# Performance work log

Measured on AMD Instinct MI355X. Metric: run time of the kernel, lower is better.

The kernel has to match this reference:

```python
import math
import jax, jax.numpy as jnp
from jax import lax

D_MODEL = 1024
BATCH = 8
SEQ = 2048
DEPTH = 1
DEC_BATCH = 128
DEC_SEQ = 1

D_MIX = D_MODEL
C_CONV = D_MIX // 2
CONV_WIDTH = 31
DN_HEADS = 4
DN_DK = (D_MIX - C_CONV) // DN_HEADS
DN_DV = DN_DK
DN_QK = DN_HEADS * DN_DK
DN_V = DN_HEADS * DN_DV
QKV_COLS = 2 * DN_QK + DN_V
SHORT_CONV = 4
DN_CHUNK = 64
N_MEM = 256
MEM_HEADS = 4
MEM_HD = D_MODEL // MEM_HEADS
D_FF = -(-8 * D_MODEL // (3 * 256)) * 256

O_GLU_A = 0
O_GLU_B = C_CONV
O_QKV = 2 * C_CONV
O_Z = O_QKV + QKV_COLS
O_BETA = O_Z + DN_V
O_DECAY = O_BETA + DN_HEADS
IN_COLS = O_DECAY + DN_HEADS


def rms_norm(x, g, eps=1e-6):
    xf = x.astype(jnp.float32)
    y = xf * lax.rsqrt(jnp.mean(xf * xf, axis=-1, keepdims=True) + eps)
    return (y * g.astype(jnp.float32)).astype(x.dtype)


def layer_norm(x, g, b, eps=1e-5):
    xf = x.astype(jnp.float32)
    mu = jnp.mean(xf, axis=-1, keepdims=True)
    xc = xf - mu
    y = xc * lax.rsqrt(jnp.mean(xc * xc, axis=-1, keepdims=True) + eps)
    return (y * g.astype(jnp.float32) + b.astype(jnp.float32)).astype(x.dtype)


def l2_norm(x, eps=1e-6):
    return x * lax.rsqrt(jnp.sum(x * x, axis=-1, keepdims=True) + eps)


def causal_depthwise_conv(x, buf, w):
    xp = jnp.concatenate([buf.astype(x.dtype), x], axis=1)
    y = lax.conv_general_dilated(xp, w[:, None, :].astype(x.dtype), window_strides=(1,), padding='VALID',
                                 dimension_numbers=('NWC', 'WIO', 'NWC'), feature_group_count=x.shape[-1])
    return y, xp[:, xp.shape[1] - (w.shape[0] - 1):]


def gated_delta_chunked(q, k, v, g, beta, s0):
    bsz, seq = q.shape[0], q.shape[1]
    c = min(DN_CHUNK, seq)
    n = -(-seq // c)
    pad = n * c - seq
    if pad:
        padw = lambda t: jnp.pad(t, [(0, 0), (0, pad)] + [(0, 0)] * (t.ndim - 2))
        q, k, v, g, beta = padw(q), padw(k), padw(v), padw(g), padw(beta)

    def chunks(t):
        t = t.reshape((bsz, n, c) + t.shape[2:])
        return jnp.swapaxes(jnp.swapaxes(t, 0, 1), 2, 3)

    q, k, v, g, beta = chunks(q), chunks(k), chunks(v), chunks(g), chunks(beta)
    gc = jnp.cumsum(g, axis=-1)
    incl = jnp.tril(jnp.ones((c, c), dtype=bool))
    strict = jnp.tril(jnp.ones((c, c), dtype=bool), k=-1)
    decay = jnp.exp(jnp.where(incl, gc[..., :, None] - gc[..., None, :], -jnp.inf))
    kb = k * beta[..., None]
    lower = jnp.where(strict, jnp.einsum('nbhid,nbhjd->nbhij', kb, k) * decay, 0.0)
    a_mat = lower + jnp.eye(c, dtype=lower.dtype)
    u = lax.linalg.triangular_solve(a_mat, v * beta[..., None], left_side=True, lower=True, unit_diagonal=True)
    w = lax.linalg.triangular_solve(a_mat, kb * jnp.exp(gc)[..., None], left_side=True, lower=True,
                                    unit_diagonal=True)
    qk = jnp.where(incl, jnp.einsum('nbhid,nbhjd->nbhij', q, k) * decay, 0.0)

    def step(s, xs):
        q_i, k_i, u_i, w_i, g_i, qk_i = xs
        v_new = u_i - jnp.einsum('bhcd,bhde->bhce', w_i, s)
        o_i = (jnp.einsum('bhcd,bhde->bhce', q_i * jnp.exp(g_i)[..., None], s)
               + jnp.einsum('bhij,bhje->bhie', qk_i, v_new))
        g_last = g_i[..., -1]
        k_dec = k_i * jnp.exp(g_last[..., None] - g_i)[..., None]
        s = s * jnp.exp(g_last)[..., None, None] + jnp.einsum('bhcd,bhce->bhde', k_dec, v_new)
        return s, o_i

    s_fin, o = lax.scan(step, s0, (q, k, u, w, gc, qk))
    o = jnp.swapaxes(jnp.swapaxes(o, 2, 3), 0, 1).reshape(bsz, n * c, o.shape[2], o.shape[-1])[:, :seq]
    return o, s_fin


def parallel_mixer(h, conv_buf, sc_buf, s0, w_in, conv_w, conv_b, conv_ln_g, conv_ln_b, sc_w, a_log, dt_bias,
                   dn_norm, w_out):
    bsz, seq, _ = h.shape
    p = h @ w_in
    u = p[..., O_GLU_A:O_GLU_B] * jax.nn.sigmoid(p[..., O_GLU_B:O_QKV])
    c, new_conv_buf = causal_depthwise_conv(u, conv_buf, conv_w)
    c = jax.nn.silu(layer_norm(c + conv_b, conv_ln_g, conv_ln_b))
    qkv, new_sc_buf = causal_depthwise_conv(p[..., O_QKV:O_Z], sc_buf, sc_w)
    qkv = jax.nn.silu(qkv).astype(jnp.float32)
    q = l2_norm(qkv[..., :DN_QK].reshape(bsz, seq, DN_HEADS, DN_DK)) * (DN_DK ** -0.5)
    k = l2_norm(qkv[..., DN_QK:2 * DN_QK].reshape(bsz, seq, DN_HEADS, DN_DK))
    v = qkv[..., 2 * DN_QK:].reshape(bsz, seq, DN_HEADS, DN_DV)
    beta = jax.nn.sigmoid(p[..., O_BETA:O_DECAY].astype(jnp.float32))
    g = -jnp.exp(a_log.astype(jnp.float32)) * jax.nn.softplus(
        p[..., O_DECAY:IN_COLS].astype(jnp.float32) + dt_bias.astype(jnp.float32))
    o, s_new = gated_delta_chunked(q, k, v, g, beta, s0.astype(jnp.float32))
    z = p[..., O_Z:O_BETA].reshape(bsz, seq, DN_HEADS, DN_DV).astype(jnp.float32)
    o = rms_norm(o, dn_norm) * jax.nn.silu(z)
    d = o.reshape(bsz, seq, DN_V).astype(h.dtype)
    y = jnp.concatenate([c, d], axis=-1) @ w_out
    return y, new_conv_buf, new_sc_buf, s_new.astype(h.dtype)


def memory_kv(mem, norm_mem_kv, w_mk, w_mv):
    bsz, n_mem, _ = mem.shape
    m = rms_norm(mem, norm_mem_kv)
    k = (m @ w_mk).reshape(bsz, n_mem, MEM_HEADS, MEM_HD)
    v = (m @ w_mv).reshape(bsz, n_mem, MEM_HEADS, MEM_HD)
    return k, v


def memory_attend(h, mem_k, mem_v, w_mq, w_mo):
    bsz, seq, _ = h.shape
    q = (h @ w_mq).reshape(bsz, seq, MEM_HEADS, MEM_HD)
    s = jnp.einsum('blhd,bmhd->bhlm', q.astype(jnp.float32), mem_k.astype(jnp.float32)) * (MEM_HD ** -0.5)
    pr = jax.nn.softmax(s, axis=-1)
    o = jnp.einsum('bhlm,bmhd->blhd', pr, mem_v.astype(jnp.float32)).astype(h.dtype)
    return o.reshape(bsz, seq, MEM_HEADS * MEM_HD) @ w_mo


def swiglu(h, w_gate, w_up, w_down):
    return (jax.nn.silu(h @ w_gate) * (h @ w_up)) @ w_down


def decoder_layer(x, conv_buf, sc_buf, s0, mem_k, mem_v, norm_mix, w_in, conv_w, conv_b, conv_ln_g, conv_ln_b,
                  sc_w, a_log, dt_bias, dn_norm, w_out, norm_mem_q, w_mq, w_mo, norm_ffn, w_gate, w_up, w_down):
    y, conv_buf, sc_buf, s = parallel_mixer(rms_norm(x, norm_mix), conv_buf, sc_buf, s0, w_in, conv_w, conv_b,
                                            conv_ln_g, conv_ln_b, sc_w, a_log, dt_bias, dn_norm, w_out)
    x = x + y
    x = x + memory_attend(rms_norm(x, norm_mem_q), mem_k, mem_v, w_mq, w_mo)
    x = x + swiglu(rms_norm(x, norm_ffn), w_gate, w_up, w_down)
    return x, conv_buf, sc_buf, s


def setup_inputs(seed: int = 0) -> dict:
    key = jax.random.key(seed)
    ks = jax.random.split(key, 32)

    def nrm(k, shape, scale):
        return jax.random.normal(k, shape, jnp.float32) * scale

    def gain(k, shape):
        return 1.0 + 0.05 * jax.random.normal(k, shape, jnp.float32)

    dt = jnp.exp(jax.random.uniform(ks[10], (DEPTH, DN_HEADS), jnp.float32, math.log(1e-3), math.log(1e-1)))
    return {
        'x_prompt': nrm(ks[0], (BATCH, SEQ, D_MODEL), 1.0),
        'x_sample': nrm(ks[1], (DEC_BATCH, DEC_SEQ, D_MODEL), 1.0),
        'mem_prompt': nrm(ks[2], (BATCH, N_MEM, D_MODEL), 1.0),
        'cache_conv': nrm(ks[3], (DEPTH, DEC_BATCH, CONV_WIDTH - 1, C_CONV), 0.5),
        'state_short_conv': nrm(ks[4], (DEPTH, DEC_BATCH, SHORT_CONV - 1, QKV_COLS), 1.0),
        'state_delta': nrm(ks[5], (DEPTH, DEC_BATCH, DN_HEADS, DN_DK, DN_DV), 0.1),
        'cache_mem_k': nrm(ks[6], (DEPTH, DEC_BATCH, N_MEM, MEM_HEADS, MEM_HD), 1.0),
        'cache_mem_v': nrm(ks[7], (DEPTH, DEC_BATCH, N_MEM, MEM_HEADS, MEM_HD), 1.0),
        'norm_mix': gain(ks[8], (DEPTH, D_MODEL)),
        'w_in': nrm(ks[9], (DEPTH, D_MODEL, IN_COLS), D_MODEL ** -0.5),
        'conv_w': nrm(ks[11], (DEPTH, CONV_WIDTH, C_CONV), CONV_WIDTH ** -0.5),
        'conv_b': nrm(ks[12], (DEPTH, C_CONV), 0.02),
        'conv_ln_g': gain(ks[13], (DEPTH, C_CONV)),
        'conv_ln_b': nrm(ks[14], (DEPTH, C_CONV), 0.02),
        'sc_w': nrm(ks[15], (DEPTH, SHORT_CONV, QKV_COLS), SHORT_CONV ** -0.5),
        'a_log': jnp.log(jax.random.uniform(ks[16], (DEPTH, DN_HEADS), jnp.float32, 1.0, 16.0)),
        'dt_bias': dt + jnp.log(-jnp.expm1(-dt)),
        'dn_norm': gain(ks[17], (DEPTH, DN_DV)),
        'w_out': nrm(ks[18], (DEPTH, D_MIX, D_MODEL), D_MIX ** -0.5),
        'norm_mem_q': gain(ks[19], (DEPTH, D_MODEL)),
        'norm_mem_kv': gain(ks[20], (DEPTH, D_MODEL)),
        'w_mq': nrm(ks[21], (DEPTH, D_MODEL, MEM_HEADS * MEM_HD), D_MODEL ** -0.5),
        'w_mk': nrm(ks[22], (DEPTH, D_MODEL, MEM_HEADS * MEM_HD), D_MODEL ** -0.5),
        'w_mv': nrm(ks[23], (DEPTH, D_MODEL, MEM_HEADS * MEM_HD), D_MODEL ** -0.5),
        'w_mo': nrm(ks[24], (DEPTH, MEM_HEADS * MEM_HD, D_MODEL), (MEM_HEADS * MEM_HD) ** -0.5),
        'norm_ffn': gain(ks[25], (DEPTH, D_MODEL)),
        'w_gate': nrm(ks[26], (DEPTH, D_MODEL, D_FF), D_MODEL ** -0.5),
        'w_up': nrm(ks[27], (DEPTH, D_MODEL, D_FF), D_MODEL ** -0.5),
        'w_down': nrm(ks[28], (DEPTH, D_FF, D_MODEL), D_FF ** -0.5),
        'norm_f': gain(ks[29], (D_MODEL,)),
    }


def reference(x_prompt, x_sample, mem_prompt, cache_conv, state_short_conv, state_delta, cache_mem_k, cache_mem_v,
              norm_mix, w_in, conv_w, conv_b, conv_ln_g, conv_ln_b, sc_w, a_log, dt_bias, dn_norm, w_out,
              norm_mem_q, norm_mem_kv, w_mq, w_mk, w_mv, w_mo, norm_ffn, w_gate, w_up, w_down, norm_f):
    bp = x_prompt.shape[0]
    dt_ = x_prompt.dtype
    xp, xs = x_prompt, x_sample
    conv_p, sc_p, dl_p, mk_p, mv_p = [], [], [], [], []
    conv_s, sc_s, dl_s = [], [], []
    for l in range(DEPTH):
        lw = (norm_mix[l], w_in[l], conv_w[l], conv_b[l], conv_ln_g[l], conv_ln_b[l], sc_w[l], a_log[l],
              dt_bias[l], dn_norm[l], w_out[l], norm_mem_q[l], w_mq[l], w_mo[l], norm_ffn[l], w_gate[l],
              w_up[l], w_down[l])
        mk, mv = memory_kv(mem_prompt, norm_mem_kv[l], w_mk[l], w_mv[l])
        xp, cb, sb, st = decoder_layer(
            xp, jnp.zeros((bp, CONV_WIDTH - 1, C_CONV), dt_), jnp.zeros((bp, SHORT_CONV - 1, QKV_COLS), dt_),
            jnp.zeros((bp, DN_HEADS, DN_DK, DN_DV), dt_), mk, mv, *lw)
        conv_p.append(cb); sc_p.append(sb); dl_p.append(st); mk_p.append(mk); mv_p.append(mv)
        xs, cb, sb, st = decoder_layer(xs, cache_conv[l], state_short_conv[l], state_delta[l], cache_mem_k[l],
                                       cache_mem_v[l], *lw)
        conv_s.append(cb); sc_s.append(sb); dl_s.append(st)
    y_prompt = rms_norm(xp, norm_f)
    y_sample = rms_norm(xs, norm_f)
    return (y_prompt, y_sample, jnp.stack(conv_p), jnp.stack(sc_p), jnp.stack(dl_p), jnp.stack(mk_p),
            jnp.stack(mv_p), jnp.stack(conv_s), jnp.stack(sc_s), jnp.stack(dl_s))
```

## Files before the change

kernel.hip:

```cpp
#include <hip/hip_runtime.h>
#include <cstdio>
#include <cstdint>
#define MK_PER_PHASE 0
namespace pg8 {
#define PG8_LAS __attribute__((address_space(3)))
typedef unsigned short bf16_t;
typedef short bf16x8 __attribute__((ext_vector_type(8)));
typedef float f32x4 __attribute__((ext_vector_type(4)));
typedef unsigned u32x4 __attribute__((ext_vector_type(4)));
constexpr int BM = 256, BK = 64, HALF = 128, HTB = HALF * BK * 2  , STAGE_BYTES = 8 * HTB, NXCD = 8, WGM = 8;

__host__ __device__ __forceinline__ int lds_byte(int r, int c) { const int st = (r >> 4) * 2 + (c >> 5), rr = r & 15, cc = c & 31, ob = rr * 64 + cc * 2; return st * 1024 + (ob ^ (((ob >> 9) & 1) << 5)); }
__host__ __device__ __forceinline__ void stage_rc(int b, int& R, int& C) { const int st = b / 1024, sb = b % 1024, swz = sb ^ (((sb >> 9) & 1) << 5); R = (st >> 1) * 16 + swz / 64; C = (st & 1) * 32 + (swz % 64) / 2; }
__host__ __device__ __forceinline__ int perm32(int rho) { const int n = rho >> 4, i = rho & 15; return 8 * (i >> 2) + 4 * n + (i & 3); }

struct Unit { int pm, pn; };
struct Gemm { const bf16_t* A; const bf16_t* Bt; int M, N, K; };

struct StaticOrder {
    int nM, nN, nwg, G, c;
    __host__ __device__ __forceinline__ void init(int M, int N, int G_, int c_) { nM = M / BM; nN = N / BM; nwg = nM * nN; G = G_; c = c_; }
    __host__ __device__ __forceinline__ bool next(int i, Unit& u) const {
        const long L = (long)i * G + c; if (L >= nwg) return false;
        int wgid = (int)L; { const int q = nwg / NXCD, r = nwg % NXCD, xcd = wgid % NXCD, off = wgid / NXCD; wgid = (xcd < r ? xcd * (q + 1) : r * (q + 1) + (xcd - r) * q) + off; }
// ... 481 lines not shown
#pragma unroll
    for (int i = 0; i < 8; ++i) { LAS float* d = scr + (8 * i + (lane >> 3)) * 33 + (lane & 7) * 4; d[0] = v[i][0]; d[1] = v[i][1]; d[2] = v[i][2]; d[3] = v[i][3]; }
    LDS_WAIT(); asm volatile("" ::: "memory");
    const int c = lane & 7;
    float gv[8];
#pragma unroll
    for (int i = 0; i < 8; ++i) gv[i] = j.gain ? j.gain[j.k0 + 8 * c + i] : 1.f;
#pragma unroll
    for (int q = 0; q < 4; ++q) { const int n = (lane >> 3) + 8 * q; const LAS float* s = scr + (8 * c) * 33 + n;
        v4u o; o.x = pk2(s[0 * 33] * gv[0], s[1 * 33] * gv[1]); o.y = pk2(s[2 * 33] * gv[2], s[3 * 33] * gv[3]); o.z = pk2(s[4 * 33] * gv[4], s[5 * 33] * gv[5]); o.w = pk2(s[6 * 33] * gv[6], s[7 * 33] * gv[7]);
        *(GAS v4u*)(j.WT + (size_t)(j.r0 + n) * j.K + j.k0 + 8 * c) = o; }
    LDS_WAIT(); asm volatile("" ::: "memory");
}
__device__ __forceinline__ float softplusf_(float x) { return x > 20.f ? x : log1pf(__expf(x)); }

__device__ __forceinline__ void p0_prologue(const Args& A, Frame& F) {
    LAS float* scr = (LAS float*)(F.lds + RING_OFF + F.wave * 8448);
    const int gw = F.vcu * NWAVES + F.wave, NGW = F.G * NWAVES;
    unsigned char* ws = A.ws;
    const float* const pWMK = A.in[I_WMK]; const float* const pWMV = A.in[I_WMV]; const float* const pWG = A.in[I_WG]; const float* const pWU = A.in[I_WU];
    const float* const pXP = A.in[I_XP]; const float* const pXS = A.in[I_XS];
    constexpr int I_A = 96 * 16, I_B = 32 * 16, I_D = 64 * 16, I_F = 176 * 16, I_G = 32 * 44;
    constexpr int NITEMS = I_A + I_B + I_B + I_D + I_B + I_F + I_G;
    const float* const pWIN = A.in[I_WIN]; const float* const pWOUT = A.in[I_WOUT]; const float* const pWMQ = A.in[I_WMQ]; const float* const pWMO = A.in[I_WMO]; const float* const pWD = A.in[I_WD];
    const float* const pNMQ = A.in[I_NMQ]; const float* const pNFFN = A.in[I_NFFN];
#define TR_DECODE(J, IT) do { int r = (IT); \
        if (r < I_A) { const int nb = r % 96, kb = r / 96, j0 = 32 * nb; int src = j0; \
            if (j0 < 1024) { const int tile = j0 >> 8, local = j0 & 255; src = local < 128 ? 128 * tile + local : 512 + 128 * tile + (local - 128); } \
            J = TrJob{pWIN, nullptr, (bf16*)(ws + WS_WIN), INC, 64 * kb, src, DM, j0}; break; } r -= I_A; \
        if (r < I_B) { const int nb = r % 32, kb = r / 32; J = TrJob{pWOUT, nullptr, (bf16*)(ws + WS_WOUT), DM, 64 * kb, 32 * nb, DM, 32 * nb}; break; } r -= I_B; \
        if (r < I_B) { const int nb = r % 32, kb = r / 32; J = TrJob{pWMQ, pNMQ, (bf16*)(ws + WS_WMQ), DM, 64 * kb, 32 * nb, DM, 32 * nb}; break; } r -= I_B; \
        if (r < I_D) { const int nb = r % 64, kb = r / 64, j0 = 32 * nb; const bool isv = j0 >= 1024; \
            J = TrJob{isv ? pWMV : pWMK, nullptr, (bf16*)(ws + WS_WMKV), DM, 64 * kb, isv ? j0 - 1024 : j0, DM, j0}; break; } r -= I_D; \
        if (r < I_B) { const int nb = r % 32, kb = r / 32; J = TrJob{pWMO, nullptr, (bf16*)(ws + WS_WMO), DM, 64 * kb, 32 * nb, DM, 32 * nb}; break; } r -= I_B; \
        if (r < I_F) { const int nb = r % 176, kb = r / 176, j0 = 32 * nb, tile = j0 >> 8, local = j0 & 255; const bool up = local >= 128; \
            J = TrJob{up ? pWU : pWG, pNFFN, (bf16*)(ws + WS_WGU), DFF, 64 * kb, 128 * tile + (up ? local - 128 : local), DM, j0}; break; } r -= I_F; \
        { const int nb = r % 32, kb = r / 32; J = TrJob{pWD, nullptr, (bf16*)(ws + WS_WDN), DM, 64 * kb, 32 * nb, DFF, 32 * nb}; } } while (0)
    {
        TrJob jc, jn; f32x4 vc[8], vn[8];
        int it = gw;
        if (it < NITEMS) { TR_DECODE(jc, it); tr_load(jc, F.lane, vc); }
#pragma unroll 1
        for (; it < NITEMS; it += NGW) {
            const int itn = it + NGW;
            if (itn < NITEMS) { TR_DECODE(jn, itn); tr_load(jn, F.lane, vn); }
            tr_finish(jc, vc, scr, F.lane);
            jc = jn;
#pragma unroll
            for (int i = 0; i < 8; ++i) vc[i] = vn[i];
        }
    }
#undef TR_DECODE
    {
        bf16* H = (bf16*)(ws + WS_RB); float* BG = (float*)(ws + WS_BG);
        const float* win = A.in[I_WIN]; const float* gain = A.in[I_NMIX];
        float w8[4][4][8];
#pragma unroll
        for (int j = 0; j < 4; ++j)
#pragma unroll
            for (int i = 0; i < 4; ++i) { const int k = 256 * j + 4 * F.lane + i; const f32x4 a = *(const f32x4*)(win + (size_t)k * INC + 3072), b = *(const f32x4*)(win + (size_t)k * INC + 3076);
                w8[j][i][0] = a[0]; w8[j][i][1] = a[1]; w8[j][i][2] = a[2]; w8[j][i][3] = a[3]; w8[j][i][4] = b[0]; w8[j][i][5] = b[1]; w8[j][i][6] = b[2]; w8[j][i][7] = b[3]; }
        f32x4 gn[4];
#pragma unroll
        for (int j = 0; j < 4; ++j) gn[j] = *(const f32x4*)(gain + 256 * j + 4 * F.lane);
        const f32x4 alog4 = *(const f32x4*)A.in[I_ALOG], dtb4 = *(const f32x4*)A.in[I_DTB];
        const bool hi5 = (F.lane & 32) != 0, b4 = (F.lane & 16) != 0, b3 = (F.lane & 8) != 0; const int cidx = (hi5 ? 4 : 0) + (b4 ? 2 : 0) + (b3 ? 1 : 0), c3 = cidx & 3;
        const float myea = expf(c3 == 0 ? alog4[0] : c3 == 1 ? alog4[1] : c3 == 2 ? alog4[2] : alog4[3]);
// ... 81 lines not shown
#pragma unroll
    for (int tt = 0; tt < 8; ++tt) {
        float cur[8]; { const v4u x = *(const GAS v4u*)(PB + (size_t)(b * SEQ + t0 + tt) * PBLD + 512 + ch0); unpack8(x, cur); }
        float y[8]; float ss = 0.f;
#pragma unroll
        for (int i = 0; i < 8; ++i) { const float a = wsc[0][i] * win[0][i] + wsc[1][i] * win[1][i] + wsc[2][i] * win[2][i] + wsc[3][i] * cur[i]; y[i] = silu(a); ss += y[i] * y[i]; }
        if (p < 2) { ss = row16_sum(ss);
            const float sc = __builtin_amdgcn_rsqf(ss + 1e-6f) * (p == 0 ? 0.08838834764831845f : 1.f);
#pragma unroll
            for (int i = 0; i < 8; ++i) y[i] *= sc; }
        *(GAS v4u*)(QC + (size_t)(b * SEQ + t0 + tt) * QKVN + ch0) = pack8(y);
#pragma unroll
        for (int i = 0; i < 8; ++i) { win[0][i] = win[1][i]; win[1][i] = win[2][i]; win[2][i] = cur[i]; }
    }
}
__device__ __forceinline__ void conv_tile(const Args& A, Frame& F, int b, int tile) {
    const bf16* PB = (const bf16*)(A.ws + WS_RA); bf16* CD = (bf16*)(A.ws + WS_RB);
    int oz; asm volatile("v_mov_b32 %0, 0" : "=v"(oz));
    const int row0 = b * SEQ + tile * 64;
    LAS float* Y = (LAS float*)(F.lds + RING_OFF);
    if (F.wave < 4) {
        const unsigned rb = (unsigned)(b * SEQ + tile * 64);
#pragma unroll 1
        for (int pass = (A.pad & 8) ? 2 : 0; pass < 2; ++pass) {
            const int c = F.tid + 256 * pass + oz;
            float w[CW];
#pragma unroll
            for (int j = 0; j < CW; ++j) w[j] = A.in[I_CONVW][j * CC + c];
            const float bias = A.in[I_CONVB][c];
            float u[38]; float nx[8];
#pragma unroll
            for (int i = 0; i < 30; ++i) { const int tk = tile * 64 - 30 + i; const unsigned tkc = tk < 0 ? 0u : (unsigned)tk; const float vv = bf2f(PB[(unsigned)(b * SEQ + tkc) * (unsigned)PBLD + (unsigned)c]); u[i] = (tk >= 0) ? vv : 0.f; }
#pragma unroll
            for (int i = 0; i < 8; ++i) nx[i] = bf2f(PB[(rb + (unsigned)i) * (unsigned)PBLD + (unsigned)c]);
#pragma unroll 1
            for (int seg = 0; seg < 8; ++seg) {
#pragma unroll
                for (int i = 0; i < 8; ++i) u[30 + i] = nx[i];
                if (seg < 7) {
#pragma unroll
                    for (int i = 0; i < 8; ++i) nx[i] = bf2f(PB[(rb + (unsigned)(seg * 8 + 8 + i)) * (unsigned)PBLD + (unsigned)c]); }
#pragma unroll
                for (int t = 0; t < 8; ++t) { float a = bias;
#pragma unroll
                    for (int j = 0; j < CW; ++j) a += w[j] * u[t + j];
                    Y[(seg * 8 + t) * CC + c] = a; }
#pragma unroll
                for (int i = 0; i < 30; ++i) u[i] = u[i + 8];
            }
        }
    } else {
        const int t0 = tile * 64 + 16 * (F.wave - 4);
        _Pragma("unroll 1") for (int q = (A.pad & 32) ? 4 : 0; q < 4; ++q) short_conv_part(A, F, b, t0 + 8 * (q & 1), q >> 1, oz);
    }
    __syncthreads();
    if (F.wave < 4) {
        const int ch0 = 8 * F.lane + oz;
        const f32x4 g0 = *(const f32x4*)(A.in[I_LNG] + ch0), g1 = *(const f32x4*)(A.in[I_LNG] + ch0 + 4), b0 = *(const f32x4*)(A.in[I_LNB] + ch0), b1 = *(const f32x4*)(A.in[I_LNB] + ch0 + 4);
#pragma unroll 2
        for (int tt = (A.pad & 16) ? 16 : 0; tt < 16; ++tt) { const int t = 16 * F.wave + tt;
            f32x4 y0 = *(const LAS f32x4*)(Y + t * CC + ch0), y1 = *(const LAS f32x4*)(Y + t * CC + ch0 + 4);
            const float mean = wave_sum((y0[0] + y0[1]) + (y0[2] + y0[3]) + (y1[0] + y1[1]) + (y1[2] + y1[3])) * (1.f / CC);
            y0 = y0 - mean; y1 = y1 - mean;
            const float var = wave_sum((y0[0] * y0[0] + y0[1] * y0[1]) + (y0[2] * y0[2] + y0[3] * y0[3]) + (y1[0] * y1[0] + y1[1] * y1[1]) + (y1[2] * y1[2] + y1[3] * y1[3])) * (1.f / CC);
            const float rstd = __builtin_amdgcn_rsqf(var + 1e-5f);
            y0 = y0 * rstd * g0 + b0; y1 = y1 * rstd * g1 + b1;
            float o[8];
#pragma unroll
            for (int i = 0; i < 4; ++i) { o[i] = silu(y0[i]); o[4 + i] = silu(y1[i]); }
            *(GAS v4u*)(CD + (size_t)(row0 + t) * DM + ch0) = pack8(o); }
        if (tile == 31) {
            const int c = 2 * F.tid;
            float* oc = A.out + OUT_CONVP + (size_t)b * 30 * CC;
            unsigned tv[30];
#pragma unroll
            for (int j = 0; j < 30; ++j) tv[j] = *(const GAS unsigned*)(PB + (size_t)(b * SEQ + SEQ - 30 + j) * PBLD + c);
            __builtin_amdgcn_sched_barrier(0);
#pragma unroll
            for (int j = 0; j < 30; ++j) *(f32x2v*)(oc + j * CC + c) = (f32x2v){bflo(tv[j]), bfhi(tv[j])};
            float* os = A.out + OUT_SCP + (size_t)b * 3 * QKVN;
            unsigned sv[9];
#pragma unroll
            for (int q = 0; q < 9; ++q) { const int e = 2 * (F.tid + q * 256); const int j = e / QKVN, ch = e % QKVN; sv[q] = *(const GAS unsigned*)(PB + (size_t)(b * SEQ + SEQ - 3 + j) * PBLD + 512 + ch); }
            __builtin_amdgcn_sched_barrier(0);
#pragma unroll
            for (int q = 0; q < 9; ++q) *(f32x2v*)(os + 2 * (F.tid + q * 256)) = (f32x2v){bflo(sv[q]), bfhi(sv[q])};
        }
    } else {
        _Pragma("unroll 1") for (int q = (A.pad & 32) ? 2 : 0; q < 2; ++q) short_conv_part(A, F, b, tile * 64 + 16 * (F.wave - 4) + 8 * q, 2, oz);
    }
    __syncthreads();
}
__device__ __forceinline__ void conv_sample(const Args& A, Frame& F, int s) {
    const bf16* PB = (const bf16*)(A.ws + WS_RA); bf16* CD = (bf16*)(A.ws + WS_RB); bf16* QC = (bf16*)(A.ws + WS_RC);
    const int c = F.tid; const size_t row = (size_t)MP + s;
    LAS float* Y = (LAS float*)(F.lds + RING_OFF);
    {
        const float* cache = A.in[I_CCONV] + (size_t)s * 30 * CC; float* oc = A.out + OUT_CONVS + (size_t)s * 30 * CC;
        const float us = bf2f(PB[row * PBLD + c]);
        float a = A.in[I_CONVB][c];
        float cv[30], wv[31];
#pragma unroll
        for (int j = 0; j < 30; ++j) { cv[j] = cache[j * CC + c]; wv[j] = A.in[I_CONVW][j * CC + c]; }
        wv[30] = A.in[I_CONVW][30 * CC + c];
        __builtin_amdgcn_sched_barrier(0);
#pragma unroll
        for (int j = 0; j < 30; ++j) { a += wv[j] * cv[j]; oc[j * CC + c] = (j < 29) ? cv[j + 1] : us; }
        a += wv[30] * us;
        Y[c] = a;
// ... 1 lines not shown
    __syncthreads();
    if (F.wave == 7) {
        const int ch0 = 8 * F.lane;
        const f32x4 g0 = *(const f32x4*)(A.in[I_LNG] + ch0), g1 = *(const f32x4*)(A.in[I_LNG] + ch0 + 4), b0 = *(const f32x4*)(A.in[I_LNB] + ch0), b1 = *(const f32x4*)(A.in[I_LNB] + ch0 + 4);
        f32x4 y0 = *(const LAS f32x4*)(Y + ch0), y1 = *(const LAS f32x4*)(Y + ch0 + 4);
        const float mean = wave_sum((y0[0] + y0[1]) + (y0[2] + y0[3]) + (y1[0] + y1[1]) + (y1[2] + y1[3])) * (1.f / CC);
        y0 = y0 - mean; y1 = y1 - mean;
        const float var = wave_sum((y0[0] * y0[0] + y0[1] * y0[1]) + (y0[2] * y0[2] + y0[3] * y0[3]) + (y1[0] * y1[0] + y1[1] * y1[1]) + (y1[2] * y1[2] + y1[3] * y1[3])) * (1.f / CC);
        const float rstd = 1.f / sqrtf(var + 1e-5f);
        y0 = y0 * rstd * g0 + b0; y1 = y1 * rstd * g1 + b1;
        float o[8];
#pragma unroll
        for (int i = 0; i < 4; ++i) { o[i] = silu(y0[i]); o[4 + i] = silu(y1[i]); }
        *(GAS v4u*)(CD + row * DM + ch0) = pack8(o);
    }
    if (F.wave < 3) {
        const int p = F.wave; const int ch0 = 512 * p + 8 * F.lane;
        const float* st = A.in[I_SSC] + (size_t)s * 3 * QKVN; float* os = A.out + OUT_SCS + (size_t)s * 3 * QKVN;
        float win[3][8], cur[8], y[8];
#pragma unroll
        for (int j = 0; j < 3; ++j) { const f32x4 a = *(const f32x4*)(st + j * QKVN + ch0), bb = *(const f32x4*)(st + j * QKVN + ch0 + 4);
#pragma unroll
            for (int i = 0; i < 4; ++i) { win[j][i] = a[i]; win[j][4 + i] = bb[i]; } }
        { const v4u x = *(const GAS v4u*)(PB + row * PBLD + 512 + ch0); unpack8(x, cur); }
        float ss = 0.f;
#pragma unroll
        for (int i = 0; i < 8; ++i) { float a = 0.f;
#pragma unroll
            for (int j = 0; j < 3; ++j) a += A.in[I_SCW][j * QKVN + ch0 + i] * win[j][i];
            a += A.in[I_SCW][3 * QKVN + ch0 + i] * cur[i]; y[i] = silu(a); ss += y[i] * y[i]; }
        if (p < 2) { ss = row16_sum(ss);
            const float sc = (1.f / sqrtf(ss + 1e-6f)) * (p == 0 ? 0.08838834764831845f : 1.f);
#pragma unroll
            for (int i = 0; i < 8; ++i) y[i] *= sc; }
        *(GAS v4u*)(QC + row * QKVN + ch0) = pack8(y);
#pragma unroll
        for (int j = 0; j < 3; ++j) { f32x4 a, bb;
#pragma unroll
            for (int i = 0; i < 4; ++i) { a[i] = (j < 2) ? win[j + 1][i] : cur[i]; bb[i] = (j < 2) ? win[j + 1][4 + i] : cur[4 + i]; }
            *(f32x4*)(os + j * QKVN + ch0) = a; *(f32x4*)(os + j * QKVN + ch0 + 4) = bb; }
    }
    __syncthreads();
}

__device__ __forceinline__ bf16x8 lds_frag16(const LAS unsigned char* p) { return *(const LAS bf16x8*)p; }
__device__ __forceinline__ void d1_chunk(const Args& A, Frame& F, int ci) {
    using pg8::f32x4;
    const int b = ci >> 7, h = (ci >> 5) & 3, n = ci & 31; const int row0 = b * SEQ + n * 64;
    const bf16* QC = (const bf16*)(A.ws + WS_RC); const float* BG = (const float*)(A.ws + WS_BG);
    float* Ug = (float*)(A.ws + WS_U) + (size_t)ci * 8192; bf16* Wg = (bf16*)(A.ws + WS_W) + (size_t)ci * 8192; bf16* QGg = (bf16*)(A.ws + WS_QG) + (size_t)ci * 8192;
    bf16* KDTg = (bf16*)(A.ws + WS_KDT) + (size_t)ci * 8192; bf16* QKg = (bf16*)(A.ws + WS_QK) + (size_t)ci * 4096; float* GLg = (float*)(A.ws + WS_GL);
    constexpr int OFF_K = 0, OFF_Q = 17408, OFF_VBT = 34816, OFF_KBGT = 53248, OFF_L = 71680, OFF_T = 89088, OFF_GC = 98304, OFF_BETA = 98560, OFF_EG = 98816, OFF_TM = 99072, OFF_X = 116480, LS = 68;
    LAS unsigned char* L = F.lds + RING_OFF;
    LAS float* gcs = (LAS float*)(L + OFF_GC); LAS float* betas = (LAS float*)(L + OFF_BETA); LAS float* egs = (LAS float*)(L + OFF_EG); LAS float* Lm = (LAS float*)(L + OFF_L); LAS float* Tm = (LAS float*)(L + OFF_TM); LAS float* Xm = (LAS float*)(L + OFF_X);
    const int fr = F.lane & 15, fq = F.lane >> 4;
    if (F.wave == 0) {
        float g = BG[(size_t)(row0 + F.lane) * 8 + 4 + h]; const float be = BG[(size_t)(row0 + F.lane) * 8 + h];
#pragma unroll
        for (int o = 1; o < 64; o <<= 1) { const float v = __shfl_up(g, o); if (F.lane >= o) g += v; }
        gcs[F.lane] = g; betas[F.lane] = be; egs[F.lane] = __expf(g);
    }
    __syncthreads();
    {
        const int t = F.tid >> 3, part = F.tid & 7;
        const bf16* rp = QC + (size_t)(row0 + t) * QKVN + h * 128 + part * 16;
        const v4u q0 = *(const GAS v4u*)(rp), q1 = *(const GAS v4u*)(rp + 8), k0 = *(const GAS v4u*)(rp + 512), k1 = *(const GAS v4u*)(rp + 520), v0 = *(const GAS v4u*)(rp + 1024), v1 = *(const GAS v4u*)(rp + 1032);
        *(LAS v4u*)(L + OFF_K + t * 272 + part * 32) = k0; *(LAS v4u*)(L + OFF_K + t * 272 + part * 32 + 16) = k1;
        *(LAS v4u*)(L + OFF_Q + t * 272 + part * 32) = q0; *(LAS v4u*)(L + OFF_Q + t * 272 + part * 32 + 16) = q1;
        const float be = betas[t], beg = be * egs[t];
        float kf[16], vf[16];
        { float tmp[8]; unpack8(k0, tmp);
#pragma unroll
          for (int i = 0; i < 8; ++i) kf[i] = tmp[i]; unpack8(k1, tmp);
#pragma unroll
          for (int i = 0; i < 8; ++i) kf[8 + i] = tmp[i]; unpack8(v0, tmp);
#pragma unroll
          for (int i = 0; i < 8; ++i) vf[i] = tmp[i]; unpack8(v1, tmp);
#pragma unroll
          for (int i = 0; i < 8; ++i) vf[8 + i] = tmp[i]; }
#pragma unroll
        for (int i = 0; i < 16; ++i) { const int d = part * 16 + i;
// ... 223 lines not shown
    const v4u zz = *(const GAS v4u*)(PB + (size_t)m * PBLD + 2048 + ch0); float z[8]; unpack8(zz, z);
    float ss = (o0[0] * o0[0] + o0[1] * o0[1]) + (o0[2] * o0[2] + o0[3] * o0[3]) + (o1[0] * o1[0] + o1[1] * o1[1]) + (o1[2] * o1[2] + o1[3] * o1[3]);
    ss = row16_sum(ss);
    const float rstd = 1.f / sqrtf(ss * (1.f / 128.f) + RMS_EPS);
    float d[8];
#pragma unroll
    for (int i = 0; i < 4; ++i) { d[i] = o0[i] * rstd * n0[i] * silu(z[i]); d[4 + i] = o1[i] * rstd * n1[i] * silu(z[4 + i]); }
    *(GAS v4u*)(CD + (size_t)m * DM + 512 + ch0) = pack8(d);
}
__device__ __forceinline__ void ogate_phase(const Args& A, Frame& F, int blk, int nblk) {
    const int gw = blk * NWAVES + F.wave, NGW = nblk * NWAVES; const int ch0 = 8 * F.lane;
    const f32x4 n0 = *(const f32x4*)(A.in[I_DNN] + (ch0 & 127)), n1 = *(const f32x4*)(A.in[I_DNN] + (ch0 & 127) + 4);
    for (int m = gw; m < MP; m += NGW) ogate_row(A, F, m, n0, n1);
}
__device__ __forceinline__ void sample_mixer(const Args& A, Frame& F, int s) {
    conv_sample(A, F, s);
    VM_WAIT(); __syncthreads();
    delta_sample_seq(A, F, s);
    VM_WAIT(); __syncthreads();
    if (F.wave == 0) { const int ch0 = 8 * F.lane; const f32x4 n0 = *(const f32x4*)(A.in[I_DNN] + (ch0 & 127)), n1 = *(const f32x4*)(A.in[I_DNN] + (ch0 & 127) + 4); ogate_row(A, F, MP + s, n0, n1); }
}

__device__ __forceinline__ void attn_issue(const Args& A, Frame& F, int st, int b, int h, LAS unsigned char* slot) {
    const bf16* KB = (const bf16*)(A.ws + WS_KB); const bf16* VT = (const bf16*)(A.ws + WS_VT);
#pragma unroll
    for (int it = 0; it < 4; ++it) {
        const int idx = it * 512 + F.tid; const bf16* src;
        if (st < 4) { const int r = idx >> 5, p = idx & 31, c = p ^ (r & 15); src = KB + (size_t)(b * NMEM + 64 * st + r) * DM + h * MHD + 8 * c; }
        else { const int r = idx >> 3, p = idx & 7, c = p ^ ((r >> 1) & 7); src = VT + (size_t)(h * MHD + r) * (NB * NMEM) + b * NMEM + 64 * (st - 4) + 8 * c; }
        __builtin_amdgcn_global_load_lds((const unsigned*)src, (LAS unsigned*)(slot + it * 8192 + F.wave * 1024), 16, 0, 0);
    }
// ... 232 lines not shown
    bf16* const AO = (bf16*)(ws + WS_RD); bf16* const X1B = (bf16*)(ws + WS_RE); \
    float* const SS1 = (float*)(ws + WS_CTL) + CW_SS1; float* const SS2 = (float*)(ws + WS_CTL) + CW_SS2; float* const SS3 = (float*)(ws + WS_CTL) + CW_SS3; float* const SSD = (float*)(ws + WS_CTL) + 163840; \
    (void)RA; (void)RB; (void)RC; (void)AO; (void)X1B; (void)SS1; (void)SS2; (void)SS3; (void)SSD;

    if (IN(0)) { p0_prologue(A, F); if (BOTH(0)) GRID_BAR(); }
    if (IN(1)) { PH_PTRS
        { pg8::Gemm g{RB, (const bf16*)(ws + WS_WIN), MP, 3072, DM}; pg8::StaticOrder S; S.init(MP, 3072, F.G, (int)blockIdx.x);
          pg8::EpiIn E{RA};
          pg8::gemm_phase<pg8::EpiIn, pg8::StaticOrder, true, true>(F.lds + RING_OFF, g, S, E); }
        { const SEpiIn E{RA + (size_t)MP * PBLD};
          for (int i = F.G - 1 - (int)blockIdx.x; i < 96 * 4; i += F.G) small_gemm_item<4>(F, RB + (size_t)MP * DM, (const bf16*)(ws + WS_WIN), i >> 5, (i >> 2) & 7, i & 3, E); }
        if (BOTH(1)) GRID_BAR();
    }
    if (IN(2)) {
        for (int it = F.vcu; it < 256; it += F.G) { const int b = it >> 5, tile = it & 31;
#ifdef PROBE_PH
            if (!(args.pad & 1))
#endif
            conv_tile(A, F, b, tile);
            VM_WAIT(); __syncthreads();
#ifdef PROBE_PH
            if (!(args.pad & 2))
#endif
            _Pragma("unroll 1") for (int h = 0; h < NH; ++h) d1_chunk(A, F, (b * NH + h) * 32 + tile); }
#ifdef PROBE_PH
        if (!(args.pad & 4))
#endif
        for (int s = F.G - 1 - F.vcu; s < DEC; s += F.G) sample_mixer(A, F, s);
        if (BOTH(2)) GRID_BAR();
    }
    if (IN(3)) { PH_PTRS
        if ((int)blockIdx.x < 128) {
            const int u = ((int)blockIdx.x & 7) * 16 + ((int)blockIdx.x >> 3);
            scan_unit(A, F, u >> 4, (u >> 2) & 3, 2 * (u & 3));
        } else if ((int)blockIdx.x < 192) {
            pg8::Gemm g{(const bf16*)(ws + WS_MEMN), (const bf16*)(ws + WS_WMKV), NB * NMEM, 2048, DM}; pg8::StaticOrder S; S.init(NB * NMEM, 2048, 64, (int)blockIdx.x - 128);
            pg8::EpiKV E{A.out + OUT_MKP, A.out + OUT_MVP, (bf16*)(ws + WS_KB), (bf16*)(ws + WS_VT)};
            pg8::gemm_phase<pg8::EpiKV, pg8::StaticOrder, true, true>(F.lds + RING_OFF, g, S, E);
        }
        { const SEpiRes<0> SE{A.in[I_XS], nullptr, nullptr, X1B + (size_t)MP * DM, (REPK(3) ? SSD : SS1) + MP};
          for (int i = F.G - 1 - (int)blockIdx.x; i < 32 * 4; i += F.G) small_gemm_item<4>(F, RB + (size_t)MP * DM, (const bf16*)(ws + WS_WOUT), i >> 5, (i >> 2) & 7, i & 3, SE); }
        if (BOTH(3)) GRID_BAR();
    }
    if (IN(4)) { PH_PTRS
        ogate_phase(A, F, F.vcu, F.G);
        { const SEpiQ SE{RB + (size_t)MP * DM, SS1 + MP, ATT_C2};
          for (int i = F.G - 1 - (int)blockIdx.x; i < 32 * 4; i += F.G) small_gemm_item<4>(F, X1B + (size_t)MP * DM, (const bf16*)(ws + WS_WMQ), i >> 5, (i >> 2) & 7, i & 3, SE); }
        if (BOTH(4)) GRID_BAR();
    }
    if (IN(5)) { PH_PTRS
        const bool stream_first = (((int)blockIdx.x >> 3) & 1) != 0;
        if (stream_first) { _Pragma("unroll 1") for (int it = F.vcu; it < DEC * NH; it += F.G) attn_sample(A, F, it >> 2, it & 3); }
        { pg8::Gemm g{RB, (const bf16*)(ws + WS_WOUT), MP, DM, DM}; pg8::StaticOrder S; S.init(MP, DM, F.G, (int)blockIdx.x);
// ... 80 lines not shown
```

Measured before the change: 865.7 us.

## Rebalance phases: defer weight conversion and width-31 conv into scan phase

Splits the prologue weight transpose/convert so only the weights needed early (in-proj, out-proj, mem K/V) are converted up front. The rest (mem-q, mem-out, FFN) are converted in phase 3 by blocks not busy with the scan or the K/V GEMM. It also splits the conv tile into a short-conv part, which stays in phase 2, and a width-31 conv plus LayerNorm part that moves to phase 3 on the spare blocks. The sample conv is split the same way. The delta chunk loads are software-prefetched one head ahead, and the aim is to shorten the critical phase-2 and prologue paths by filling idle blocks, at the cost of more work and register pressure in phase 3.

```diff
diff --git a/kernel.hip b/kernel.hip
--- a/kernel.hip
+++ b/kernel.hip
@@ -519,43 +519,44 @@
 }
 __device__ __forceinline__ float softplusf_(float x) { return x > 20.f ? x : log1pf(__expf(x)); }
 
-__device__ __forceinline__ void p0_prologue(const Args& A, Frame& F) {
+constexpr int TR_IA = 96 * 16, TR_IB = 32 * 16, TR_ID = 64 * 16, TR_IF = 176 * 16, TR_IG = 32 * 44, TR_N1 = TR_IA + TR_IB + TR_ID, TR_N = TR_N1 + TR_IB + TR_IB + TR_IF + TR_IG;
+__device__ __forceinline__ void weights_phase(const Args& A, Frame& F, int first, int last, int w, int nw) {
     LAS float* scr = (LAS float*)(F.lds + RING_OFF + F.wave * 8448);
-    const int gw = F.vcu * NWAVES + F.wave, NGW = F.G * NWAVES;
     unsigned char* ws = A.ws;
     const float* const pWMK = A.in[I_WMK]; const float* const pWMV = A.in[I_WMV]; const float* const pWG = A.in[I_WG]; const float* const pWU = A.in[I_WU];
-    const float* const pXP = A.in[I_XP]; const float* const pXS = A.in[I_XS];
-    constexpr int I_A = 96 * 16, I_B = 32 * 16, I_D = 64 * 16, I_F = 176 * 16, I_G = 32 * 44;
-    constexpr int NITEMS = I_A + I_B + I_B + I_D + I_B + I_F + I_G;
     const float* const pWIN = A.in[I_WIN]; const float* const pWOUT = A.in[I_WOUT]; const float* const pWMQ = A.in[I_WMQ]; const float* const pWMO = A.in[I_WMO]; const float* const pWD = A.in[I_WD];
     const float* const pNMQ = A.in[I_NMQ]; const float* const pNFFN = A.in[I_NFFN];
 #define TR_DECODE(J, IT) do { int r = (IT); \
-        if (r < I_A) { const int nb = r % 96, kb = r / 96, j0 = 32 * nb; int src = j0; \
+        if (r < TR_IA) { const int nb = r % 96, kb = r / 96, j0 = 32 * nb; int src = j0; \
             if (j0 < 1024) { const int tile = j0 >> 8, local = j0 & 255; src = local < 128 ? 128 * tile + local : 512 + 128 * tile + (local - 128); } \
-            J = TrJob{pWIN, nullptr, (bf16*)(ws + WS_WIN), INC, 64 * kb, src, DM, j0}; break; } r -= I_A; \
-        if (r < I_B) { const int nb = r % 32, kb = r / 32; J = TrJob{pWOUT, nullptr, (bf16*)(ws + WS_WOUT), DM, 64 * kb, 32 * nb, DM, 32 * nb}; break; } r -= I_B; \
-        if (r < I_B) { const int nb = r % 32, kb = r / 32; J = TrJob{pWMQ, pNMQ, (bf16*)(ws + WS_WMQ), DM, 64 * kb, 32 * nb, DM, 32 * nb}; break; } r -= I_B; \
-        if (r < I_D) { const int nb = r % 64, kb = r / 64, j0 = 32 * nb; const bool isv = j0 >= 1024; \
-            J = TrJob{isv ? pWMV : pWMK, nullptr, (bf16*)(ws + WS_WMKV), DM, 64 * kb, isv ? j0 - 1024 : j0, DM, j0}; break; } r -= I_D; \
-        if (r < I_B) { const int nb = r % 32, kb = r / 32; J = TrJob{pWMO, nullptr, (bf16*)(ws + WS_WMO), DM, 64 * kb, 32 * nb, DM, 32 * nb}; break; } r -= I_B; \
-        if (r < I_F) { const int nb = r % 176, kb = r / 176, j0 = 32 * nb, tile = j0 >> 8, local = j0 & 255; const bool up = local >= 128; \
-            J = TrJob{up ? pWU : pWG, pNFFN, (bf16*)(ws + WS_WGU), DFF, 64 * kb, 128 * tile + (up ? local - 128 : local), DM, j0}; break; } r -= I_F; \
+            J = TrJob{pWIN, nullptr, (bf16*)(ws + WS_WIN), INC, 64 * kb, src, DM, j0}; break; } r -= TR_IA; \
+        if (r < TR_IB) { const int nb = r % 32, kb = r / 32; J = TrJob{pWOUT, nullptr, (bf16*)(ws + WS_WOUT), DM, 64 * kb, 32 * nb, DM, 32 * nb}; break; } r -= TR_IB; \
+        if (r < TR_ID) { const int nb = r % 64, kb = r / 64, j0 = 32 * nb; const bool isv = j0 >= 1024; \
+            J = TrJob{isv ? pWMV : pWMK, nullptr, (bf16*)(ws + WS_WMKV), DM, 64 * kb, isv ? j0 - 1024 : j0, DM, j0}; break; } r -= TR_ID; \
+        if (r < TR_IB) { const int nb = r % 32, kb = r / 32; J = TrJob{pWMQ, pNMQ, (bf16*)(ws + WS_WMQ), DM, 64 * kb, 32 * nb, DM, 32 * nb}; break; } r -= TR_IB; \
+        if (r < TR_IB) { const int nb = r % 32, kb = r / 32; J = TrJob{pWMO, nullptr, (bf16*)(ws + WS_WMO), DM, 64 * kb, 32 * nb, DM, 32 * nb}; break; } r -= TR_IB; \
+        if (r < TR_IF) { const int nb = r % 176, kb = r / 176, j0 = 32 * nb, tile = j0 >> 8, local = j0 & 255; const bool up = local >= 128; \
+            J = TrJob{up ? pWU : pWG, pNFFN, (bf16*)(ws + WS_WGU), DFF, 64 * kb, 128 * tile + (up ? local - 128 : local), DM, j0}; break; } r -= TR_IF; \
         { const int nb = r % 32, kb = r / 32; J = TrJob{pWD, nullptr, (bf16*)(ws + WS_WDN), DM, 64 * kb, 32 * nb, DFF, 32 * nb}; } } while (0)
-    {
-        TrJob jc, jn; f32x4 vc[8], vn[8];
-        int it = gw;
-        if (it < NITEMS) { TR_DECODE(jc, it); tr_load(jc, F.lane, vc); }
+    TrJob jc, jn; f32x4 vc[8], vn[8];
+    int it = first + w;
+    if (it < last) { TR_DECODE(jc, it); tr_load(jc, F.lane, vc); }
 #pragma unroll 1
-        for (; it < NITEMS; it += NGW) {
-            const int itn = it + NGW;
-            if (itn < NITEMS) { TR_DECODE(jn, itn); tr_load(jn, F.lane, vn); }
-            tr_finish(jc, vc, scr, F.lane);
-            jc = jn;
-#pragma unroll
-            for (int i = 0; i < 8; ++i) vc[i] = vn[i];
-        }
+    for (; it < last; it += nw) {
+        const int itn = it + nw;
+        if (itn < last) { TR_DECODE(jn, itn); tr_load(jn, F.lane, vn); }
+        tr_finish(jc, vc, scr, F.lane);
+        jc = jn;
+#pragma unroll
+        for (int i = 0; i < 8; ++i) vc[i] = vn[i];
     }
 #undef TR_DECODE
+}
+__device__ __forceinline__ void p0_prologue(const Args& A, Frame& F) {
+    const int gw = F.vcu * NWAVES + F.wave, NGW = F.G * NWAVES;
+    unsigned char* ws = A.ws;
+    const float* const pXP = A.in[I_XP]; const float* const pXS = A.in[I_XS];
+    weights_phase(A, F, 0, TR_N1, gw, NGW);
     {
         bf16* H = (bf16*)(ws + WS_RB); float* BG = (float*)(ws + WS_BG);
         const float* win = A.in[I_WIN]; const float* gain = A.in[I_NMIX];
@@ -667,51 +668,60 @@
         for (int i = 0; i < 8; ++i) { win[0][i] = win[1][i]; win[1][i] = win[2][i]; win[2][i] = cur[i]; }
     }
 }
-__device__ __forceinline__ void conv_tile(const Args& A, Frame& F, int b, int tile) {
+__device__ __forceinline__ void short_conv_tile(const Args& A, Frame& F, int b, int tile) {
+    const bf16* PB = (const bf16*)(A.ws + WS_RA);
+    int oz; asm volatile("v_mov_b32 %0, 0" : "=v"(oz));
+#pragma unroll 1
+    for (int p = 0; p < 3; ++p) short_conv_part(A, F, b, tile * 64 + 8 * F.wave, p, oz);
+    if (tile == 31) {
+        float* os = A.out + OUT_SCP + (size_t)b * 3 * QKVN;
+        float sv[9];
+#pragma unroll
+        for (int q = 0; q < 9; ++q) { const int e = F.tid + q * (NWAVES * 64); const int j = e / QKVN, ch = e % QKVN; sv[q] = bf2f(PB[(size_t)(b * SEQ + SEQ - 3 + j) * PBLD + 512 + ch]); }
+        __builtin_amdgcn_sched_barrier(0);
+#pragma unroll
+        for (int q = 0; q < 9; ++q) os[F.tid + q * (NWAVES * 64)] = sv[q];
+    }
+}
+__device__ __forceinline__ void conv31_tile(const Args& A, Frame& F, int b, int tile) {
     const bf16* PB = (const bf16*)(A.ws + WS_RA); bf16* CD = (bf16*)(A.ws + WS_RB);
     int oz; asm volatile("v_mov_b32 %0, 0" : "=v"(oz));
     const int row0 = b * SEQ + tile * 64;
     LAS float* Y = (LAS float*)(F.lds + RING_OFF);
-    if (F.wave < 4) {
+    {
         const unsigned rb = (unsigned)(b * SEQ + tile * 64);
+        const int c = F.tid + oz;
+        float w[CW];
+#pragma unroll
+        for (int j = 0; j < CW; ++j) w[j] = A.in[I_CONVW][j * CC + c];
+        const float bias = A.in[I_CONVB][c];
+        float u[38]; float nx[8];
+#pragma unroll
+        for (int i = 0; i < 30; ++i) { const int tk = tile * 64 - 30 + i; const unsigned tkc = tk < 0 ? 0u : (unsigned)tk; const float vv = bf2f(PB[(unsigned)(b * SEQ + tkc) * (unsigned)PBLD + (unsigned)c]); u[i] = (tk >= 0) ? vv : 0.f; }
+#pragma unroll
+        for (int i = 0; i < 8; ++i) nx[i] = bf2f(PB[(rb + (unsigned)i) * (unsigned)PBLD + (unsigned)c]);
 #pragma unroll 1
-        for (int pass = (A.pad & 8) ? 2 : 0; pass < 2; ++pass) {
-            const int c = F.tid + 256 * pass + oz;
-            float w[CW];
-#pragma unroll
-            for (int j = 0; j < CW; ++j) w[j] = A.in[I_CONVW][j * CC + c];
-            const float bias = A.in[I_CONVB][c];
-            float u[38]; float nx[8];
-#pragma unroll
-            for (int i = 0; i < 30; ++i) { const int tk = tile * 64 - 30 + i; const unsigned tkc = tk < 0 ? 0u : (unsigned)tk; const float vv = bf2f(PB[(unsigned)(b * SEQ + tkc) * (unsigned)PBLD + (unsigned)c]); u[i] = (tk >= 0) ? vv : 0.f; }
-#pragma unroll
-            for (int i = 0; i < 8; ++i) nx[i] = bf2f(PB[(rb + (unsigned)i) * (unsigned)PBLD + (unsigned)c]);
-#pragma unroll 1
-            for (int seg = 0; seg < 8; ++seg) {
-#pragma unroll
-                for (int i = 0; i < 8; ++i) u[30 + i] = nx[i];
-                if (seg < 7) {
-#pragma unroll
-                    for (int i = 0; i < 8; ++i) nx[i] = bf2f(PB[(rb + (unsigned)(seg * 8 + 8 + i)) * (unsigned)PBLD + (unsigned)c]); }
-#pragma unroll
-                for (int t = 0; t < 8; ++t) { float a = bias;
-#pragma unroll
-                    for (int j = 0; j < CW; ++j) a += w[j] * u[t + j];
-                    Y[(seg * 8 + t) * CC + c] = a; }
-#pragma unroll
-                for (int i = 0; i < 30; ++i) u[i] = u[i + 8];
-            }
-        }
-    } else {
-        const int t0 = tile * 64 + 16 * (F.wave - 4);
-        _Pragma("unroll 1") for (int q = (A.pad & 32) ? 4 : 0; q < 4; ++q) short_conv_part(A, F, b, t0 + 8 * (q & 1), q >> 1, oz);
-    }
-    __syncthreads();
-    if (F.wave < 4) {
+        for (int seg = 0; seg < 8; ++seg) {
+#pragma unroll
+            for (int i = 0; i < 8; ++i) u[30 + i] = nx[i];
+            if (seg < 7) {
+#pragma unroll
+                for (int i = 0; i < 8; ++i) nx[i] = bf2f(PB[(rb + (unsigned)(seg * 8 + 8 + i)) * (unsigned)PBLD + (unsigned)c]); }
+#pragma unroll
+            for (int t = 0; t < 8; ++t) { float a = bias;
+#pragma unroll
+                for (int j = 0; j < CW; ++j) a += w[j] * u[t + j];
+                Y[(seg * 8 + t) * CC + c] = a; }
+#pragma unroll
+            for (int i = 0; i < 30; ++i) u[i] = u[i + 8];
+        }
+    }
+    __syncthreads();
+    {
         const int ch0 = 8 * F.lane + oz;
         const f32x4 g0 = *(const f32x4*)(A.in[I_LNG] + ch0), g1 = *(const f32x4*)(A.in[I_LNG] + ch0 + 4), b0 = *(const f32x4*)(A.in[I_LNB] + ch0), b1 = *(const f32x4*)(A.in[I_LNB] + ch0 + 4);
 #pragma unroll 2
-        for (int tt = (A.pad & 16) ? 16 : 0; tt < 16; ++tt) { const int t = 16 * F.wave + tt;
+        for (int tt = 0; tt < 8; ++tt) { const int t = 8 * F.wave + tt;
             f32x4 y0 = *(const LAS f32x4*)(Y + t * CC + ch0), y1 = *(const LAS f32x4*)(Y + t * CC + ch0 + 4);
             const float mean = wave_sum((y0[0] + y0[1]) + (y0[2] + y0[3]) + (y1[0] + y1[1]) + (y1[2] + y1[3])) * (1.f / CC);
             y0 = y0 - mean; y1 = y1 - mean;
@@ -722,30 +732,21 @@
 #pragma unroll
             for (int i = 0; i < 4; ++i) { o[i] = silu(y0[i]); o[4 + i] = silu(y1[i]); }
             *(GAS v4u*)(CD + (size_t)(row0 + t) * DM + ch0) = pack8(o); }
-        if (tile == 31) {
-            const int c = 2 * F.tid;
-            float* oc = A.out + OUT_CONVP + (size_t)b * 30 * CC;
-            unsigned tv[30];
-#pragma unroll
-            for (int j = 0; j < 30; ++j) tv[j] = *(const GAS unsigned*)(PB + (size_t)(b * SEQ + SEQ - 30 + j) * PBLD + c);
-            __builtin_amdgcn_sched_barrier(0);
-#pragma unroll
-            for (int j = 0; j < 30; ++j) *(f32x2v*)(oc + j * CC + c) = (f32x2v){bflo(tv[j]), bfhi(tv[j])};
-            float* os = A.out + OUT_SCP + (size_t)b * 3 * QKVN;
-            unsigned sv[9];
-#pragma unroll
-            for (int q = 0; q < 9; ++q) { const int e = 2 * (F.tid + q * 256); const int j = e / QKVN, ch = e % QKVN; sv[q] = *(const GAS unsigned*)(PB + (size_t)(b * SEQ + SEQ - 3 + j) * PBLD + 512 + ch); }
-            __builtin_amdgcn_sched_barrier(0);
-#pragma unroll
-            for (int q = 0; q < 9; ++q) *(f32x2v*)(os + 2 * (F.tid + q * 256)) = (f32x2v){bflo(sv[q]), bfhi(sv[q])};
-        }
-    } else {
-        _Pragma("unroll 1") for (int q = (A.pad & 32) ? 2 : 0; q < 2; ++q) short_conv_part(A, F, b, tile * 64 + 16 * (F.wave - 4) + 8 * q, 2, oz);
-    }
-    __syncthreads();
-}
-__device__ __forceinline__ void conv_sample(const Args& A, Frame& F, int s) {
-    const bf16* PB = (const bf16*)(A.ws + WS_RA); bf16* CD = (bf16*)(A.ws + WS_RB); bf16* QC = (bf16*)(A.ws + WS_RC);
+    }
+    if (tile == 31) {
+        const int c = F.tid;
+        float* oc = A.out + OUT_CONVP + (size_t)b * 30 * CC;
+        float tv[30];
+#pragma unroll
+        for (int j = 0; j < 30; ++j) tv[j] = bf2f(PB[(size_t)(b * SEQ + SEQ - 30 + j) * PBLD + c]);
+        __builtin_amdgcn_sched_barrier(0);
+#pragma unroll
+        for (int j = 0; j < 30; ++j) oc[j * CC + c] = tv[j];
+    }
+    __syncthreads();
+}
+__device__ __forceinline__ void conv31_sample(const Args& A, Frame& F, int s) {
+    const bf16* PB = (const bf16*)(A.ws + WS_RA); bf16* CD = (bf16*)(A.ws + WS_RB);
     const int c = F.tid; const size_t row = (size_t)MP + s;
     LAS float* Y = (LAS float*)(F.lds + RING_OFF);
     {
@@ -777,6 +778,11 @@
         for (int i = 0; i < 4; ++i) { o[i] = silu(y0[i]); o[4 + i] = silu(y1[i]); }
         *(GAS v4u*)(CD + row * DM + ch0) = pack8(o);
     }
+    __syncthreads();
+}
+__device__ __forceinline__ void shortconv_sample(const Args& A, Frame& F, int s) {
+    const bf16* PB = (const bf16*)(A.ws + WS_RA); bf16* QC = (bf16*)(A.ws + WS_RC);
+    const size_t row = (size_t)MP + s;
     if (F.wave < 3) {
         const int p = F.wave; const int ch0 = 512 * p + 8 * F.lane;
         const float* st = A.in[I_SSC] + (size_t)s * 3 * QKVN; float* os = A.out + OUT_SCS + (size_t)s * 3 * QKVN;
@@ -807,7 +813,17 @@
 }
 
 __device__ __forceinline__ bf16x8 lds_frag16(const LAS unsigned char* p) { return *(const LAS bf16x8*)p; }
-__device__ __forceinline__ void d1_chunk(const Args& A, Frame& F, int ci) {
+struct D1In { float g, be; v4u q0, q1, k0, k1, v0, v1; };
+__device__ __forceinline__ void d1_load(const Args& A, Frame& F, int ci, D1In& I) {
+    const int b = ci >> 7, h = (ci >> 5) & 3, n = ci & 31; const int row0 = b * SEQ + n * 64;
+    const bf16* QC = (const bf16*)(A.ws + WS_RC); const float* BG = (const float*)(A.ws + WS_BG);
+    I.g = 0.f; I.be = 0.f;
+    if (F.wave == 0) { I.g = BG[(size_t)(row0 + F.lane) * 8 + 4 + h]; I.be = BG[(size_t)(row0 + F.lane) * 8 + h]; }
+    const int t = F.tid >> 3, part = F.tid & 7;
+    const bf16* rp = QC + (size_t)(row0 + t) * QKVN + h * 128 + part * 16;
+    I.q0 = *(const GAS v4u*)(rp); I.q1 = *(const GAS v4u*)(rp + 8); I.k0 = *(const GAS v4u*)(rp + 512); I.k1 = *(const GAS v4u*)(rp + 520); I.v0 = *(const GAS v4u*)(rp + 1024); I.v1 = *(const GAS v4u*)(rp + 1032);
+}
+__device__ __forceinline__ void d1_chunk(const Args& A, Frame& F, int ci, const D1In& I) {
     using pg8::f32x4;
     const int b = ci >> 7, h = (ci >> 5) & 3, n = ci & 31; const int row0 = b * SEQ + n * 64;
     const bf16* QC = (const bf16*)(A.ws + WS_RC); const float* BG = (const float*)(A.ws + WS_BG);
@@ -818,7 +834,7 @@
     LAS float* gcs = (LAS float*)(L + OFF_GC); LAS float* betas = (LAS float*)(L + OFF_BETA); LAS float* egs = (LAS float*)(L + OFF_EG); LAS float* Lm = (LAS float*)(L + OFF_L); LAS float* Tm = (LAS float*)(L + OFF_TM); LAS float* Xm = (LAS float*)(L + OFF_X);
     const int fr = F.lane & 15, fq = F.lane >> 4;
     if (F.wave == 0) {
-        float g = BG[(size_t)(row0 + F.lane) * 8 + 4 + h]; const float be = BG[(size_t)(row0 + F.lane) * 8 + h];
+        float g = I.g; const float be = I.be;
 #pragma unroll
         for (int o = 1; o < 64; o <<= 1) { const float v = __shfl_up(g, o); if (F.lane >= o) g += v; }
         gcs[F.lane] = g; betas[F.lane] = be; egs[F.lane] = __expf(g);
@@ -826,8 +842,7 @@
     __syncthreads();
     {
         const int t = F.tid >> 3, part = F.tid & 7;
-        const bf16* rp = QC + (size_t)(row0 + t) * QKVN + h * 128 + part * 16;
-        const v4u q0 = *(const GAS v4u*)(rp), q1 = *(const GAS v4u*)(rp + 8), k0 = *(const GAS v4u*)(rp + 512), k1 = *(const GAS v4u*)(rp + 520), v0 = *(const GAS v4u*)(rp + 1024), v1 = *(const GAS v4u*)(rp + 1032);
+        const v4u q0 = I.q0, q1 = I.q1, k0 = I.k0, k1 = I.k1, v0 = I.v0, v1 = I.v1;
         *(LAS v4u*)(L + OFF_K + t * 272 + part * 32) = k0; *(LAS v4u*)(L + OFF_K + t * 272 + part * 32 + 16) = k1;
         *(LAS v4u*)(L + OFF_Q + t * 272 + part * 32) = q0; *(LAS v4u*)(L + OFF_Q + t * 272 + part * 32 + 16) = q1;
         const float be = betas[t], beg = be * egs[t];
@@ -1081,7 +1096,7 @@
     for (int m = gw; m < MP; m += NGW) ogate_row(A, F, m, n0, n1);
 }
 __device__ __forceinline__ void sample_mixer(const Args& A, Frame& F, int s) {
-    conv_sample(A, F, s);
+    shortconv_sample(A, F, s);
     VM_WAIT(); __syncthreads();
     delta_sample_seq(A, F, s);
     VM_WAIT(); __syncthreads();
@@ -1344,19 +1359,15 @@
     }
     if (IN(2)) {
         for (int it = F.vcu; it < 256; it += F.G) { const int b = it >> 5, tile = it & 31;
-#ifdef PROBE_PH
-            if (!(args.pad & 1))
-#endif
-            conv_tile(A, F, b, tile);
+            short_conv_tile(A, F, b, tile);
             VM_WAIT(); __syncthreads();
-#ifdef PROBE_PH
-            if (!(args.pad & 2))
-#endif
-            _Pragma("unroll 1") for (int h = 0; h < NH; ++h) d1_chunk(A, F, (b * NH + h) * 32 + tile); }
+            { D1In cur, nxt; d1_load(A, F, (b * NH) * 32 + tile, cur);
+              _Pragma("unroll 1") for (int h = 0; h < NH; ++h) { const int hn = h + 1 < NH ? h + 1 : h; d1_load(A, F, (b * NH + hn) * 32 + tile, nxt); d1_chunk(A, F, (b * NH + h) * 32 + tile, cur); cur = nxt; } } }
 #ifdef PROBE_PH
         if (!(args.pad & 4))
 #endif
         for (int s = F.G - 1 - F.vcu; s < DEC; s += F.G) sample_mixer(A, F, s);
+        for (int s = F.vcu; s < DEC; s += F.G) conv31_sample(A, F, s);
         if (BOTH(2)) GRID_BAR();
     }
     if (IN(3)) { PH_PTRS
@@ -1367,6 +1378,12 @@
             pg8::Gemm g{(const bf16*)(ws + WS_MEMN), (const bf16*)(ws + WS_WMKV), NB * NMEM, 2048, DM}; pg8::StaticOrder S; S.init(NB * NMEM, 2048, 64, (int)blockIdx.x - 128);
             pg8::EpiKV E{A.out + OUT_MKP, A.out + OUT_MVP, (bf16*)(ws + WS_KB), (bf16*)(ws + WS_VT)};
             pg8::gemm_phase<pg8::EpiKV, pg8::StaticOrder, true, true>(F.lds + RING_OFF, g, S, E);
+        } else {
+            weights_phase(A, F, TR_N1, TR_N, ((int)blockIdx.x - 192) * NWAVES + F.wave, (F.G - 192) * NWAVES);
+            __syncthreads();
+        }
+        if ((int)blockIdx.x >= 128) {
+            _Pragma("unroll 1") for (int it = (int)blockIdx.x - 128; it < 256; it += F.G - 128) conv31_tile(A, F, it >> 5, it & 31);
         }
         { const SEpiRes<0> SE{A.in[I_XS], nullptr, nullptr, X1B + (size_t)MP * DM, (REPK(3) ? SSD : SS1) + MP};
           for (int i = F.G - 1 - (int)blockIdx.x; i < 32 * 4; i += F.G) small_gemm_item<4>(F, RB + (size_t)MP * DM, (const bf16*)(ws + WS_WOUT), i >> 5, (i >> 2) & 7, i & 3, SE); }
```

Measured after the change: 836.8 us. -3.3%, faster.
